# Kernel optimization log

Hardware: AMD Instinct MI355X
Metric: run time of the kernel (lower is better)

The kernel has to match this reference:

```python
"""Hybrid bidirectional encoder layer: a multi-head latent attention branch and a differential attention branch run in parallel on the same pre-RMSNormed input.

Each branch output is multiplied by its own SiLU gate path, projected to D_MODEL, and merged with per-channel sigmoid gates computed from the input. One output projection and a residual add follow. 16 learned meta tokens are prepended before the first layer and dropped at the end.

Inputs:  x (BATCH, SEQ, D_MODEL) float32, plus parameters (see setup_inputs).
Output:  (BATCH, SEQ, D_MODEL).
"""
import math
import jax, jax.numpy as jnp
from jax import lax
import numpy as np

D_MODEL = 2048
BATCH = 8
SEQ = 2048
DEPTH = 1

N_META = 16
Q_BLOCK = 128
EPS = 1e-6

MLA_HEADS = 16
MLA_Q_RANK = 768
MLA_KV_RANK = 512
MLA_NOPE = 128
MLA_ROPE = 64
MLA_V = 128
MLA_QK = MLA_NOPE + MLA_ROPE
MLA_WIDTH = MLA_HEADS * MLA_V
ROPE_THETA = 10000.0

DIFF_HEADS = 8
DIFF_QK = 128
DIFF_V = 2 * DIFF_QK
DIFF_WIDTH = DIFF_HEADS * DIFF_V
DIFF_QK_WIDTH = DIFF_HEADS * 2 * DIFF_QK

REL_BUCKETS = 32
REL_MAX_DIST = 128

IN_SPLITS = (MLA_Q_RANK, MLA_KV_RANK, MLA_ROPE, MLA_WIDTH,
             DIFF_QK_WIDTH, DIFF_QK_WIDTH, DIFF_WIDTH, DIFF_WIDTH,
             D_MODEL, D_MODEL)
IN_WIDTH = sum(IN_SPLITS)


def rmsnorm(x, g):
    xf = x.astype(jnp.float32)
    y = xf * lax.rsqrt(jnp.mean(xf * xf, axis=-1, keepdims=True) + EPS)
    return (y * g.astype(jnp.float32)).astype(x.dtype)


def apply_rope(x, pos):
    half = x.shape[-1] // 2
    inv = ROPE_THETA ** (-jnp.arange(half, dtype=jnp.float32) / half)
    ang = pos.astype(jnp.float32)[:, None] * inv[None, :]
    cos = jnp.cos(ang)[None, :, None, :]
    sin = jnp.sin(ang)[None, :, None, :]
    x1 = x[..., :half].astype(jnp.float32)
    x2 = x[..., half:].astype(jnp.float32)
    out = jnp.concatenate([x1 * cos - x2 * sin, x2 * cos + x1 * sin], axis=-1)
    return out.astype(x.dtype)


def t5_bucket(rel):
    nb = REL_BUCKETS // 2
    max_exact = nb // 2
    ret = jnp.where(rel > 0, nb, 0)
    n = jnp.abs(rel)
    nf = jnp.maximum(n, 1).astype(jnp.float32)
    large = max_exact + (jnp.log(nf / max_exact) / math.log(REL_MAX_DIST / max_exact)
                         * (nb - max_exact)).astype(jnp.int32)
    large = jnp.minimum(large, nb - 1)
    return ret + jnp.where(n < max_exact, n, large)


def _to_blocks(t, n_blk):
    pad = n_blk * Q_BLOCK - t.shape[1]
    t = jnp.pad(t, [(0, 0), (0, pad)] + [(0, 0)] * (t.ndim - 2))
    t = t.reshape((t.shape[0], n_blk, Q_BLOCK) + t.shape[2:])
    return jnp.moveaxis(t, 1, 0)


def _from_blocks(o, L):
    o = jnp.moveaxis(o, 0, 1)
    o = o.reshape((o.shape[0], -1) + o.shape[3:])
    return o[:, :L]


def mla_attention(q, k, v):
    L = q.shape[1]
    n_blk = -(-L // Q_BLOCK)
    scale = MLA_QK ** -0.5

    def body(qb):
        s = jnp.einsum("bqhd,bkhd->bhqk", qb, k, preferred_element_type=jnp.float32) * scale
        p = jax.nn.softmax(s, axis=-1).astype(v.dtype)
        return jnp.einsum("bhqk,bkhd->bqhd", p, v)

    return _from_blocks(lax.map(body, _to_blocks(q, n_blk)), L)


def diff_attention(q1, q2, k1, k2, v, lam, rel_bias):
    L = q1.shape[1]
    n_blk = -(-L // Q_BLOCK)
    scale = DIFF_QK ** -0.5
    kpos = jnp.arange(L, dtype=jnp.int32)
    qpos_blocks = jnp.arange(n_blk * Q_BLOCK, dtype=jnp.int32).reshape(n_blk, Q_BLOCK)

    def body(args):
        q1b, q2b, qpos = args
        bias = rel_bias[t5_bucket(kpos[None, :] - qpos[:, None])]
        bias = jnp.transpose(bias, (2, 0, 1)).astype(jnp.float32)[None]
        s1 = jnp.einsum("bqhd,bkhd->bhqk", q1b, k1, preferred_element_type=jnp.float32) * scale + bias
        s2 = jnp.einsum("bqhd,bkhd->bhqk", q2b, k2, preferred_element_type=jnp.float32) * scale + bias
        a = jax.nn.softmax(s1, axis=-1) - lam * jax.nn.softmax(s2, axis=-1)
        return jnp.einsum("bhqk,bkhd->bqhd", a.astype(v.dtype), v)

    out = lax.map(body, (_to_blocks(q1, n_blk), _to_blocks(q2, n_blk), qpos_blocks))
    return _from_blocks(out, L)


def hybrid_layer(h, pos, rel_bias, norm_in, w_in, q_a_norm, kv_a_norm, w_uq, w_ukv,
                 mla_q_norm, mla_k_norm, diff_q_norm, diff_k_norm, diff_lambda,
                 diff_subln, w_branch_a, w_branch_b, w_out, layer_idx):
    B, L, _ = h.shape
    u = rmsnorm(h, norm_in)
    proj = u @ w_in
    split_at = [int(i) for i in np.cumsum(IN_SPLITS)[:-1]]
    c_q, c_kv, k_rope, z_a, q_d, k_d, v_d, z_b, g_a, g_b = jnp.split(proj, split_at, axis=-1)

    q = (rmsnorm(c_q, q_a_norm) @ w_uq).reshape(B, L, MLA_HEADS, MLA_QK)
    kv = (rmsnorm(c_kv, kv_a_norm) @ w_ukv).reshape(B, L, MLA_HEADS, MLA_NOPE + MLA_V)
    k_nope, v_a = kv[..., :MLA_NOPE], kv[..., MLA_NOPE:]
    k_r = jnp.broadcast_to(k_rope[:, :, None, :], (B, L, MLA_HEADS, MLA_ROPE))
    k = jnp.concatenate([k_nope, k_r], axis=-1)
    q = rmsnorm(q, mla_q_norm)
    k = rmsnorm(k, mla_k_norm)
    q = jnp.concatenate([q[..., :MLA_NOPE], apply_rope(q[..., MLA_NOPE:], pos)], axis=-1)
    k = jnp.concatenate([k[..., :MLA_NOPE], apply_rope(k[..., MLA_NOPE:], pos)], axis=-1)
    o_a = mla_attention(q, k, v_a).reshape(B, L, MLA_WIDTH) * jax.nn.silu(z_a)

    q_d = rmsnorm(q_d.reshape(B, L, DIFF_HEADS, 2, DIFF_QK), diff_q_norm)
    k_d = rmsnorm(k_d.reshape(B, L, DIFF_HEADS, 2, DIFF_QK), diff_k_norm)
    v_d = v_d.reshape(B, L, DIFF_HEADS, DIFF_V)
    lam_init = 0.8 - 0.6 * math.exp(-0.3 * layer_idx)
    lv = diff_lambda.astype(jnp.float32)
    lam = jnp.exp(jnp.sum(lv[0] * lv[1])) - jnp.exp(jnp.sum(lv[2] * lv[3])) + lam_init
    o_b = diff_attention(q_d[..., 0, :], q_d[..., 1, :], k_d[..., 0, :], k_d[..., 1, :],
                         v_d, lam, rel_bias)
    o_b = rmsnorm(o_b, diff_subln) * (1.0 - lam_init)
    o_b = o_b.reshape(B, L, DIFF_WIDTH) * jax.nn.silu(z_b)

    m = jax.nn.sigmoid(g_a) * (o_a @ w_branch_a) + jax.nn.sigmoid(g_b) * (o_b @ w_branch_b)
    return h + m @ w_out


def setup_inputs(seed: int = 0) -> dict:
    key = jax.random.key(seed)
    ks = jax.random.split(key, 18)
    f32 = jnp.float32

    def nrm(k, shape, scale):
        return jax.random.normal(k, shape, f32) * scale

    def gain(k, shape):
        return 1.0 + 0.02 * jax.random.normal(k, shape, f32)

    Lr = DEPTH
    return {
        "x": nrm(ks[0], (BATCH, SEQ, D_MODEL), 1.0),
        "meta_tokens": nrm(ks[1], (N_META, D_MODEL), 1.0),
        "rel_bias": nrm(ks[2], (REL_BUCKETS, DIFF_HEADS), 0.5),
        "norm_in": gain(ks[3], (Lr, D_MODEL)),
        "w_in": nrm(ks[4], (Lr, D_MODEL, IN_WIDTH), D_MODEL ** -0.5),
        "q_a_norm": gain(ks[5], (Lr, MLA_Q_RANK)),
        "kv_a_norm": gain(ks[6], (Lr, MLA_KV_RANK)),
        "w_uq": nrm(ks[7], (Lr, MLA_Q_RANK, MLA_HEADS * MLA_QK), MLA_Q_RANK ** -0.5),
        "w_ukv": nrm(ks[8], (Lr, MLA_KV_RANK, MLA_HEADS * (MLA_NOPE + MLA_V)), MLA_KV_RANK ** -0.5),
        "mla_q_norm": gain(ks[9], (Lr, MLA_QK)),
        "mla_k_norm": gain(ks[10], (Lr, MLA_QK)),
        "diff_q_norm": gain(ks[11], (Lr, DIFF_QK)),
        "diff_k_norm": gain(ks[12], (Lr, DIFF_QK)),
        "diff_lambda": nrm(ks[13], (Lr, 4, DIFF_QK), 0.1),
        "diff_subln": gain(ks[14], (Lr, DIFF_V)),
        "w_branch_a": nrm(ks[15], (Lr, MLA_WIDTH, D_MODEL), MLA_WIDTH ** -0.5),
        "w_branch_b": nrm(ks[16], (Lr, DIFF_WIDTH, D_MODEL), DIFF_WIDTH ** -0.5),
        "w_out": nrm(ks[17], (Lr, D_MODEL, D_MODEL), D_MODEL ** -0.5),
    }


def reference(x, meta_tokens, rel_bias, norm_in, w_in, q_a_norm, kv_a_norm, w_uq, w_ukv,
              mla_q_norm, mla_k_norm, diff_q_norm, diff_k_norm, diff_lambda, diff_subln,
              w_branch_a, w_branch_b, w_out):
    B = x.shape[0]
    meta = jnp.broadcast_to(meta_tokens[None].astype(x.dtype), (B, N_META, x.shape[-1]))
    h = jnp.concatenate([meta, x], axis=1)
    pos = jnp.arange(h.shape[1], dtype=jnp.int32)
    for l in range(DEPTH):
        h = hybrid_layer(h, pos, rel_bias, norm_in[l], w_in[l], q_a_norm[l], kv_a_norm[l],
                         w_uq[l], w_ukv[l], mla_q_norm[l], mla_k_norm[l], diff_q_norm[l],
                         diff_k_norm[l], diff_lambda[l], diff_subln[l], w_branch_a[l],
                         w_branch_b[l], w_out[l], l)
    return h[:, N_META:]
```

## Files before the change

kernel.hip:

```cpp
#include <hip/hip_runtime.h>
#include <hip/hip_cooperative_groups.h>
#include <math.h>
#include <stdint.h>
#include <cstdio>
namespace mk {
namespace cg = cooperative_groups;
#define LAS __attribute__((address_space(3)))
typedef unsigned short bf16;
typedef short bf16x8 __attribute__((ext_vector_type(8)));
typedef short s16x4 __attribute__((ext_vector_type(4)));
typedef float f32x4 __attribute__((ext_vector_type(4)));
typedef float f32x2 __attribute__((ext_vector_type(2)));
typedef float f32x16 __attribute__((ext_vector_type(16)));
typedef unsigned u32x4 __attribute__((ext_vector_type(4)));
typedef unsigned u32x2 __attribute__((ext_vector_type(2)));
typedef __bf16 bf16x2_t __attribute__((ext_vector_type(2)));
typedef __attribute__((address_space(1))) float GF;

constexpr int DM = 2048, NBATCH = 8, SEQ = 2048, NMETA = 16;
constexpr int HB = 4, MH = HB * SEQ, MHK = MH + 256;
constexpr int NIN = 15872;
constexpr int INW = 15680;
constexpr float EPS = 1e-6f, LOG2E = 1.4426950408889634f;
constexpr float QS_MLA = 0.07216878364870322f * LOG2E;
// ... 487 lines not shown
        return false;
    }
};
struct SchedP5 {
    TileOrder T; const char* MB; const char* WO;
    __device__ __forceinline__ bool next(int i, Unit& u) const {
        int pm, pn; if (!T.tile(i, pm, pn)) return false;
        u.pm = pm; u.pn = pn; u.kind = 0; u.A = MB + (size_t)pm * 256 * 2048 * 2; u.B = WO + (size_t)pn * 256 * 2048 * 2; return true;
    }
};

constexpr float NEGBIG = -1e30f;
constexpr float THR_L2 = 8.f * LOG2E;
template <int NCB> __device__ __forceinline__ int v_st(int k, int c) { const int kk = (k & ~0xC) | ((k & 4) << 1) | ((k & 8) >> 1); return ((kk >> 3) * NCB + (c >> 5)) * 512 + ((kk & 7) * 32 + (c & 31)) * 2; }
__device__ __forceinline__ int v_rd_base(int lane) { return ((lane & 3) << 3) | (((lane >> 2) & 3) << 6) | (((lane >> 4) & 1) << 5) | (((lane >> 5) & 1) << 8); }
template <int OFF> __device__ __forceinline__ s16x4 tr_read(int vb) { s16x4 r; asm volatile("ds_read_b64_tr_b16 %0, %1 offset:%2" : "=&v"(r) : "v"(vb), "i"(OFF) : "memory"); return r; }
template <int D0, int NCB> __device__ __forceinline__ void pv_one(f32x16& od, int vb, bf16x8 pa0, bf16x8 pa1, bf16x8 pa2, bf16x8 pa3) {
    constexpr int KS = NCB * 1024, HF = NCB * 512;
    const s16x4 l0 = tr_read<D0 * 512 + 0 * KS>(vb), h0 = tr_read<D0 * 512 + 0 * KS + HF>(vb), l1 = tr_read<D0 * 512 + 1 * KS>(vb), h1 = tr_read<D0 * 512 + 1 * KS + HF>(vb);
    const s16x4 l2 = tr_read<D0 * 512 + 2 * KS>(vb), h2 = tr_read<D0 * 512 + 2 * KS + HF>(vb), l3 = tr_read<D0 * 512 + 3 * KS>(vb), h3 = tr_read<D0 * 512 + 3 * KS + HF>(vb);
    asm volatile("s_waitcnt lgkmcnt(0)" ::: "memory"); SBAR();
#define PK(L, H) (bf16x8){L[0], L[1], L[2], L[3], H[0], H[1], H[2], H[3]}
    od = __builtin_amdgcn_mfma_f32_32x32x16_bf16(pa0, PK(l0, h0), od, 0, 0, 0);
    od = __builtin_amdgcn_mfma_f32_32x32x16_bf16(pa1, PK(l1, h1), od, 0, 0, 0);
    od = __builtin_amdgcn_mfma_f32_32x32x16_bf16(pa2, PK(l2, h2), od, 0, 0, 0);
    od = __builtin_amdgcn_mfma_f32_32x32x16_bf16(pa3, PK(l3, h3), od, 0, 0, 0);
#undef PK
}
template <int DV> struct PV;
template <> struct PV<128> { static __device__ __forceinline__ void run(f32x16* o, int vb, bf16x8 a, bf16x8 b, bf16x8 c, bf16x8 d) {
    pv_one<0, 4>(o[0], vb, a, b, c, d); pv_one<1, 4>(o[1], vb, a, b, c, d); pv_one<2, 4>(o[2], vb, a, b, c, d); pv_one<3, 4>(o[3], vb, a, b, c, d); } };

template <int DQK, int DV, bool BIAS>
__device__ __forceinline__ void attn_pass(f32x16 (&o)[DV / 32], float& l_out, const bf16* __restrict__ Q, int ldq, const bf16* __restrict__ Kr, const bf16* __restrict__ Km, int ldk,
                                          const bf16* __restrict__ Vr, const bf16* __restrict__ Vm, int ldv, int q0, LAS unsigned char* ldsb) {
    constexpr int CPRK = DQK / 8, NKP = 64 * DQK * 2 / 8192, NVP = 64 * DV * 2 / 8192, KB = 64 * DQK * 2, VB = 64 * DV * 2, ND0 = DV / 32, NQ = DQK / 16, NCB = DV / 32;
    constexpr int GS = 2, NG = NQ / GS;
    const int tid = opaque(threadIdx.x), lane = tid & 63, r32 = lane & 31, hi = lane >> 5; const int wid = __builtin_amdgcn_readfirstlane(tid >> 6);
    char* lds = (char*)ldsb;
    char* K_lds = lds; char* V_lds = lds + 2 * KB;
    float* wsc = (float*)(lds + LDS_WSC) + wid * 64; float* al_l = wsc + 32;
    const float* btab = (const float*)(lds + LDS_BT);
    const int qw0 = q0 + wid * 32;
    bf16x8 qr[NQ];
    { const bf16* Qw = Q + (size_t)(wid * 32 + r32) * ldq + hi * 8;
#pragma unroll
      for (int d0 = 0; d0 < NQ; ++d0) qr[d0] = *(const bf16x8*)(Qw + d0 * 16); }
    const int vb0 = (int)(uintptr_t)V_lds + v_rd_base(lane);
    unsigned ksrc[NKP], vsrc[NVP];
#pragma unroll
    for (int j = 0; j < NKP; ++j) { const int off = 8192 * j + 16 * tid, row = off / (DQK * 2), cpos = (off % (DQK * 2)) >> 4; ksrc[j] = (unsigned)(row * ldk + ((cpos ^ (row & 7)) << 3)); }
#pragma unroll
    for (int j = 0; j < NVP; ++j) { const int off = 8192 * j + 16 * tid, st = off >> 9, kk = (st / NCB) * 8 + ((off & 511) >> 6), c = (st % NCB) * 32 + ((off & 63) >> 1);
        const int k = (kk & ~0xC) | ((kk & 4) << 1) | ((kk & 8) >> 1); vsrc[j] = (unsigned)(k * ldv + c); }
    const unsigned ldsw = (unsigned)wid * 1024u;
#define DMA(t, b) do { const bf16* kp = (t) == 0 ? Km : Kr + (size_t)((t) - 1) * 64 * ldk; const bf16* vp = (t) == 0 ? Vm : Vr + (size_t)((t) - 1) * 64 * ldv; \
        _Pragma("unroll") for (int j = 0; j < NKP; ++j) __builtin_amdgcn_global_load_lds((const unsigned*)(kp + ksrc[j]), (LAS unsigned*)(ldsb + (b) * KB + 8192 * j + ldsw), 16, 0, 0); \
        _Pragma("unroll") for (int j = 0; j < NVP; ++j) __builtin_amdgcn_global_load_lds((const unsigned*)(vp + vsrc[j]), (LAS unsigned*)(ldsb + 2 * KB + (b) * VB + 8192 * j + ldsw), 16, 0, 0); } while (0)
    float m_reg = NEGBIG, l_reg = 0.f;
#pragma unroll
    for (int d = 0; d < ND0; ++d) o[d] = (f32x16){0.f, 0.f, 0.f, 0.f, 0.f, 0.f, 0.f, 0.f, 0.f, 0.f, 0.f, 0.f, 0.f, 0.f, 0.f, 0.f};
#define PK4(P, BASE, OUT) do { unsigned a0 = cvtpk(P[BASE + 0], P[BASE + 1]), a1 = cvtpk(P[BASE + 2], P[BASE + 3]), b0_ = cvtpk(P[BASE + 4], P[BASE + 5]), b1_ = cvtpk(P[BASE + 6], P[BASE + 7]); \
        auto r0 = __builtin_amdgcn_permlane32_swap(a0, b0_, false, false); auto r1 = __builtin_amdgcn_permlane32_swap(a1, b1_, false, false); \
        u32x4 w = {r0[0], r1[0], r0[1], r1[1]}; OUT = __builtin_bit_cast(bf16x8, w); } while (0)
#define LOADK(KF, G_) do { _Pragma("unroll") for (int s_ = 0; s_ < GS; ++s_) { const int cb = (((G_) * GS + s_) * 16 + hi * 8) * 2; \
        KF[2 * s_] = *(const bf16x8*)(Kb + r32 * (DQK * 2) + (cb ^ ((r32 & 7) << 4))); KF[2 * s_ + 1] = *(const bf16x8*)(Kb + (32 + r32) * (DQK * 2) + (cb ^ ((r32 & 7) << 4))); } } while (0)
#define MMAK(KF, G_) do { _Pragma("unroll") for (int s_ = 0; s_ < GS; ++s_) { \
        p0 = __builtin_amdgcn_mfma_f32_32x32x16_bf16(KF[2 * s_], qr[(G_) * GS + s_], p0, 0, 0, 0); p1 = __builtin_amdgcn_mfma_f32_32x32x16_bf16(KF[2 * s_ + 1], qr[(G_) * GS + s_], p1, 0, 0, 0); } } while (0)
#define STEP(META_, TR_, B_) do { \
        f32x16 p0, p1; \
        if (META_) { \
            _Pragma("unroll") for (int r = 0; r < 16; ++r) { p1[r] = NEGBIG; \
                if (r < 8) { if (BIAS) { int idx = crow(r, hi) - NMETA - (qw0 + r32) + 128; idx = idx < 0 ? 0 : idx; p0[r] = btab[idx]; } else p0[r] = 0.f; } \
                else p0[r] = NEGBIG; } \
        } else if (BIAS) { \
            const int d = 64 * (TR_) - qw0; \
            if (d <= -154 || d >= 122) { const float bv = btab[d < 0 ? 0 : 256]; \
                _Pragma("unroll") for (int r = 0; r < 16; ++r) { p0[r] = bv; p1[r] = bv; } } \
            else { \
                _Pragma("unroll") for (int r = 0; r < 16; ++r) { int i0 = d + crow(r, hi) - r32 + 128, i1 = i0 + 32; \
                    i0 = i0 < 0 ? 0 : (i0 > 256 ? 256 : i0); i1 = i1 < 0 ? 0 : (i1 > 256 ? 256 : i1); p0[r] = btab[i0]; p1[r] = btab[i1]; } } \
        } else { \
            _Pragma("unroll") for (int r = 0; r < 16; ++r) { p0[r] = 0.f; p1[r] = 0.f; } \
        } \
        { const char* Kb = K_lds + (B_) * KB; bf16x8 kfa[2 * GS], kfb[2 * GS]; \
          LOADK(kfa, 0); \
          _Pragma("unroll") for (int g = 0; g < NG; g += 2) { \
              SBAR(); if (g + 1 < NG) LOADK(kfb, g + 1); MMAK(kfa, g); \
              SBAR(); if (g + 2 < NG) LOADK(kfa, g + 2); if (g + 1 < NG) MMAK(kfb, g + 1); } } \
        float pmax = p0[0]; \
        _Pragma("unroll") for (int r = 1; r < 16; ++r) pmax = fmaxf(pmax, p0[r]); \
        _Pragma("unroll") for (int r = 0; r < 16; ++r) pmax = fmaxf(pmax, p1[r]); \
        { auto rr = __builtin_amdgcn_permlane32_swap(__float_as_uint(pmax), __float_as_uint(pmax), false, false); pmax = fmaxf(__uint_as_float(rr[0]), __uint_as_float(rr[1])); } \
        float alpha = 1.f; \
        if (!__all(pmax - m_reg <= THR_L2)) { const float mn = fmaxf(m_reg, pmax); alpha = __builtin_amdgcn_exp2f(m_reg - mn); m_reg = mn; \
            if (hi == 0) al_l[r32] = alpha; asm volatile("s_waitcnt lgkmcnt(0)" ::: "memory"); \
            _Pragma("unroll") for (int d = 0; d < ND0; ++d) \
                _Pragma("unroll") for (int r = 0; r < 16; ++r) o[d][r] *= al_l[crow(r, hi)]; } \
        float ps = 0.f; \
        _Pragma("unroll") for (int r = 0; r < 16; ++r) { p0[r] = __builtin_amdgcn_exp2f(p0[r] - m_reg); ps += p0[r]; } \
        _Pragma("unroll") for (int r = 0; r < 16; ++r) { p1[r] = __builtin_amdgcn_exp2f(p1[r] - m_reg); ps += p1[r]; } \
        { auto rr = __builtin_amdgcn_permlane32_swap(__float_as_uint(ps), __float_as_uint(ps), false, false); ps = __uint_as_float(rr[0]) + __uint_as_float(rr[1]); } \
        l_reg = l_reg * alpha + ps; \
        bf16x8 pa0, pa1, pa2, pa3; \
        PK4(p0, 0, pa0); PK4(p0, 8, pa1); PK4(p1, 0, pa2); PK4(p1, 8, pa3); \
        SBAR(); \
        PV<DV>::run(o, vb0 + (B_) * VB, pa0, pa1, pa2, pa3); } while (0)
#define XSTEP(META_, TR_, B_) STEP(META_, TR_, B_)
    DMA(0, 0); __syncthreads();
    DMA(1, 1); XSTEP(true, 0, 0); __syncthreads();
#pragma unroll 1
    for (int t = 1; t < 33; t += 2) {
        DMA(t + 1, 0); XSTEP(false, t - 1, 1); __syncthreads();
        if (t + 2 < 33) DMA(t + 2, 1);
        XSTEP(false, t, 0); __syncthreads();
    }
#undef XSTEP
#undef STEP
#undef PK4
#undef LOADK
#undef MMAK
#undef DMA
    l_out = l_reg;
}

__device__ __forceinline__ void mla_unit(unsigned char* ws, int bl, int h, int qb, LAS unsigned char* ldsb, bool nostore = false) {
    const int tid = opaque(threadIdx.x); int lane = tid & 63, r32 = lane & 31, hi = lane >> 5; const int wid = __builtin_amdgcn_readfirstlane(tid >> 6);
    char* lds = (char*)ldsb; float* wsc = (float*)(lds + LDS_WSC) + wid * 64;
    const size_t rb = (size_t)bl * SEQ; const int q0 = qb * 256;
    const bf16* QM = (const bf16*)(wsp(ws, WS_QM)); const bf16* KM = (const bf16*)(wsp(ws, WS_KM)); const bf16* VM = (const bf16*)(wsp(ws, WS_VM));
    f32x16 o[4]; float l;
    attn_pass<192, 128, false>(o, l, QM + (rb + q0) * 3072 + h * 192, 3072, KM + rb * 3072 + h * 192, KM + (size_t)MH * 3072 + h * 192, 3072,
                               VM + rb * 2048 + h * 128, VM + (size_t)MH * 2048 + h * 128, 2048, q0, ldsb);
    lane = opaque(lane); r32 = lane & 31; hi = lane >> 5;
    if (hi == 0) wsc[r32] = l; LDS_WAIT();
    bf16* stg = (bf16*)(lds + wid * 8192);
#pragma unroll
    for (int r = 0; r < 16; ++r) { const float rl = __builtin_amdgcn_rcpf(wsc[crow(r, hi)]); const int orow = crow(r, hi);
#pragma unroll
        for (int d0 = 0; d0 < 4; ++d0) { const unsigned w = cvtpk(o[d0][r] * rl, 0.f); stg[orow * 128 + d0 * 32 + r32] = (bf16)(w & 0xffffu); } }
    LDS_WAIT();
    bf16* zp = (bf16*)(wsp(ws, WS_ZA)) + (rb + q0 + wid * 32 + (lane >> 4)) * 2048 + h * 128 + (lane & 15) * 8; const bf16* sp = stg + (lane >> 4) * 128 + (lane & 15) * 8;
#pragma unroll
    for (int i = 0; i < 8; ++i, zp += 4 * 2048, sp += 4 * 128) { asm volatile("" : "+v"(zp));
        const u32x4 s = *(const u32x4*)sp; const u32x4 z = *(const u32x4*)zp; u32x4 w;
#pragma unroll
        for (int e = 0; e < 4; ++e) w[e] = cvtpk(bflo(s[e]) * bflo(z[e]), bfhi(s[e]) * bfhi(z[e]));
        if (!nostore) *(u32x4*)zp = w; }
    __syncthreads();
}
__device__ __forceinline__ void diff_unit(unsigned char* ws, float* o1s, const float* subln, int bl, int h, int qb, LAS unsigned char* ldsb, bool nostore = false) {
    const int tid = opaque(threadIdx.x); int lane = tid & 63, r32 = lane & 31, hi = lane >> 5; const int wid = __builtin_amdgcn_readfirstlane(tid >> 6);
    char* lds = (char*)ldsb; float* wsc = (float*)(lds + LDS_WSC) + wid * 64; float* wss = (float*)(lds + LDS_WSS) + wid * 32;
    const size_t rb = (size_t)bl * SEQ; const int q0 = qb * 256;
    const bf16* QD = (const bf16*)(wsp(ws, WS_QD)); const bf16* KD = (const bf16*)(wsp(ws, WS_KD)); const bf16* VD = (const bf16*)(wsp(ws, WS_VD));
    { float* bt = (float*)(lds + LDS_BT); const float* src = (const float*)(wsp(ws, WS_TAB) + TAB_BIAS) + h * 260; for (int i = tid; i < 257; i += NTHREADS) bt[i] = src[i]; }
    __syncthreads();
    const float lam = *(const float*)(wsp(ws, WS_TAB) + TAB_LAM);
#pragma unroll 1
    for (int pass = 0; pass < 4; ++pass) {
        const int mp = pass >> 1, vh = pass & 1;
        f32x16 o[4]; float l;
        attn_pass<128, 128, true>(o, l, QD + (rb + q0) * 2048 + h * 256 + mp * 128, 2048, KD + rb * 2048 + h * 256 + mp * 128, KD + (size_t)MH * 2048 + h * 256 + mp * 128, 2048,
                                  VD + rb * 2048 + h * 256 + vh * 128, VD + (size_t)MH * 2048 + h * 256 + vh * 128, 2048, q0, ldsb);
        lane = opaque(lane); r32 = lane & 31; hi = lane >> 5;
        if (hi == 0) wsc[r32] = l; LDS_WAIT();
        GF* st = (GF*)o1s + ((size_t)blockIdx.x * 8 + wid) * (32 * 256) + vh * 128 + r32;
        if (mp == 0) {
#pragma unroll
            for (int r = 0; r < 16; ++r) { const float rl = __builtin_amdgcn_rcpf(wsc[crow(r, hi)]); GF* sp = st + crow(r, hi) * 256;
#pragma unroll
                for (int d0 = 0; d0 < 4; ++d0) sp[d0 * 32] = o[d0][r] * rl; }
        } else {
#pragma unroll
            for (int r = 0; r < 16; ++r) { const float rl = __builtin_amdgcn_rcpf(wsc[crow(r, hi)]); GF* sp = st + crow(r, hi) * 256; float sq = 0.f;
#pragma unroll
                for (int d0 = 0; d0 < 4; ++d0) { const float y = sp[d0 * 32] - lam * (o[d0][r] * rl); sp[d0 * 32] = y; sq += y * y; }
                sq += __shfl_xor(sq, 1); sq += __shfl_xor(sq, 2); sq += __shfl_xor(sq, 4); sq += __shfl_xor(sq, 8); sq += __shfl_xor(sq, 16);
// ... 95 lines not shown
#define MK_REPEAT -1
#endif
#define MK_REP(n) ((MK_REPEAT == (n)) ? 2 : ((n) == 9 ? 0 : 1))
#define WSL() kws()
template <int half> __device__ __forceinline__ void run_half(LAS unsigned char* lds, const XcdBarrier& xb, int G, int bx, int vcu) {
        unsigned char* ws;
        for (int rep = 0; rep < MK_REP(1); ++rep) { ws = WSL(); if (MK_ON(1)) { SchedP1 S; S.T.init(33, 62, G, bx); S.U = (const char*)kout() + (size_t)64 * 1024 * 1024 + (size_t)half * MH * 2048 * 2; S.Umeta = (const char*)(wsp(ws, WS_UMETA)); S.W = (const char*)(wsp(ws, WS_WIN));
          EpiP1 E{ws, kin(11), kin(12)};
          gemm_phase(lds, 2048, 2048, 32, S, E); } }
        xcd_barrier(xb);
        for (int rep = 0; rep < MK_REP(2); ++rep) { ws = WSL(); if (MK_ON(2)) { SchedP2Q S; S.T.init(32, 16, G, bx); S.CQ = (const char*)(wsp(ws, WS_CQ)); S.W = (const char*)(wsp(ws, WS_WUQ)); EpiP2Q E{ws, kin(9)};
          gemm_phase(lds, 768, 768, 12, S, E); }
        ws = WSL(); if (MK_ON(3)) { SchedP2KV S; S.T.init(33, 16, G, bx); S.CKV = (const char*)(wsp(ws, WS_CKV)); S.W = (const char*)(wsp(ws, WS_WUKV)); EpiP2KV E{ws, kin(10)};
          gemm_phase(lds, 512, 512, 8, S, E); } }
        xcd_barrier(xb);
        for (int rep = 0; rep < MK_REP(3); ++rep) { const bool ns = (rep + 1 < MK_REP(3)); ws = WSL(); { const int x = vcu >> 5, v = vcu & 31;
          float* o1s = half == 0 ? kout() : (float*)(wsp(ws, WS_WIN));
          if (G == 256) {
              if (MK_ON(4)) for (int i = 0; i < 2; ++i) { const int pair = 8 * x + 4 * i + (v >> 3); mla_unit(ws, pair >> 4, pair & 15, v & 7, lds, ns); }
              if (MK_ON(5)) { const int pair = 4 * x + (v >> 3); diff_unit(ws, o1s, kin(14), pair >> 3, pair & 7, v & 7, lds, ns); }
          } else {
              if (MK_ON(4)) for (int uidx = bx; uidx < 512; uidx += G) mla_unit(ws, uidx >> 7, (uidx >> 3) & 15, uidx & 7, lds, ns);
              if (MK_ON(5)) for (int uidx = bx; uidx < 256; uidx += G) diff_unit(ws, o1s, kin(14), uidx >> 6, (uidx >> 3) & 7, uidx & 7, lds, ns);
          } } }
        xcd_barrier(xb);
        for (int rep = 0; rep < MK_REP(6); ++rep) { ws = WSL(); if (MK_ON(6)) { SchedP4 S; S.T.init(32, 8, G, bx); S.OA = (const char*)(wsp(ws, WS_ZA)); S.OB = (const char*)(wsp(ws, WS_ZB)); S.WA = (const char*)(wsp(ws, WS_WA)); S.WB = (const char*)(wsp(ws, WS_WB)); S.dbg = kdbg();
          EpiP4 E{ws, kdbg()}; gemm_phase(lds, 2048, 2048, 32, S, E); } }
        xcd_barrier(xb);
        for (int rep = 0; rep < MK_REP(7); ++rep) { ws = WSL(); if (MK_ON(7)) { SchedP5 S; S.T.init(32, 8, G, bx); S.MB = (const char*)(wsp(ws, WS_MB)); S.WO = (const char*)(wsp(ws, WS_WO));
          EpiP5 E{kin(0) + (size_t)half * MH * DM, kout() + (size_t)half * MH * DM}; gemm_phase(lds, 2048, 2048, 32, S, E); } }
    }
__global__ void __launch_bounds__(NTHREADS, 2) mega(Params p) {
    extern __shared__ __attribute__((aligned(16))) unsigned char lds_raw[];
    LAS unsigned char* lds = (LAS unsigned char*)lds_raw;
    cg::grid_group grid = cg::this_grid();
    const int G = gridDim.x, bx = blockIdx.x; const int vcu = (G % 8 == 0) ? (bx % 8) * (G / 8) + bx / 8 : bx;
    if (threadIdx.x < 2) ((LAS unsigned*)(lds + LDS_MISC))[threadIdx.x] = 0u;
    __syncthreads();
    const XcdBarrier xb = xcd_barrier_post((unsigned*)(kws() + WS_CTL) + 4096, (volatile LAS unsigned*)(lds + LDS_MISC));
    for (int rep = 0; rep < MK_REP(0); ++rep) { if (MK_ON(0)) p0_prologue(lds, vcu, G); }
    grid.sync();
    for (int rep = 0; rep < MK_REP(9); ++rep) xcd_barrier(xb);
    run_half<0>(lds, xb, G, bx, vcu);
    run_half<1>(lds, xb, G, bx, vcu);
}
}
extern "C" void kernel_launch(void* const* d_in, const int* in_sizes, int n_in, void* d_out, int out_size, void* d_ws, size_t ws_size, hipStream_t stream) {
    static int grid_blocks = 0;
    if (!grid_blocks) {
        int dev = 0, cus = 0, per_cu = 0;
        (void)hipGetDevice(&dev);
        (void)hipDeviceGetAttribute(&cus, hipDeviceAttributeMultiprocessorCount, dev);
        (void)hipFuncSetAttribute((const void*)mk::mega, hipFuncAttributeMaxDynamicSharedMemorySize, mk::LDS_BYTES);
        (void)hipOccupancyMaxActiveBlocksPerMultiprocessor(&per_cu, (const void*)mk::mega, mk::NTHREADS, mk::LDS_BYTES);
        if (per_cu < 1) per_cu = 1;
        grid_blocks = cus * per_cu;
        if (ws_size < mk::WS_CTL + mk::CTL_BYTES) { fprintf(stderr, "kernel_launch: workspace too small: %zu < %zu\n", ws_size, (size_t)mk::WS_END); grid_blocks = -1; }
    }
    if (grid_blocks < 0) return;
// ... 9 lines not shown
```

Baseline: 3.003 ms.

## Triple-buffer attention K/V, fold max-shift into MFMA init, remap blocks by XCD

Reworks the attention inner loop to use three rotating K/V LDS buffers, so the DMA for tile t+2 is issued inside the current step. This replaces the previous two-buffer scheme that needed a full __syncthreads between steps. The online softmax now subtracts the running max through the MFMA accumulator init (negm) and rescales only when the max grows past a threshold. The K swizzle changes for DQK=128, and V reads use the ds_read_tr builtin with software-pipelined loads. Block indices are also re-ranked per XCD using an atomic counter for better locality, at the cost of extra LDS pressure, more register use and more complex synchronization.

```diff
diff --git a/kernel.hip b/kernel.hip
--- a/kernel.hip
+++ b/kernel.hip
@@ -525,31 +525,30 @@
 constexpr float THR_L2 = 8.f * LOG2E;
 template <int NCB> __device__ __forceinline__ int v_st(int k, int c) { const int kk = (k & ~0xC) | ((k & 4) << 1) | ((k & 8) >> 1); return ((kk >> 3) * NCB + (c >> 5)) * 512 + ((kk & 7) * 32 + (c & 31)) * 2; }
 __device__ __forceinline__ int v_rd_base(int lane) { return ((lane & 3) << 3) | (((lane >> 2) & 3) << 6) | (((lane >> 4) & 1) << 5) | (((lane >> 5) & 1) << 8); }
-template <int OFF> __device__ __forceinline__ s16x4 tr_read(int vb) { s16x4 r; asm volatile("ds_read_b64_tr_b16 %0, %1 offset:%2" : "=&v"(r) : "v"(vb), "i"(OFF) : "memory"); return r; }
-template <int D0, int NCB> __device__ __forceinline__ void pv_one(f32x16& od, int vb, bf16x8 pa0, bf16x8 pa1, bf16x8 pa2, bf16x8 pa3) {
+typedef short v4i16_t __attribute__((ext_vector_type(4)));
+typedef LAS const char* lds_cptr;
+__device__ __forceinline__ s16x4 vtr(lds_cptr p) { return __builtin_bit_cast(s16x4, __builtin_amdgcn_ds_read_tr16_b64_v4i16((LAS v4i16_t*)p)); }
+template <int NCB> __device__ __forceinline__ void pv_all(f32x16* o, lds_cptr vp, bf16x8 pa0, bf16x8 pa1, bf16x8 pa2, bf16x8 pa3) {
     constexpr int KS = NCB * 1024, HF = NCB * 512;
-    const s16x4 l0 = tr_read<D0 * 512 + 0 * KS>(vb), h0 = tr_read<D0 * 512 + 0 * KS + HF>(vb), l1 = tr_read<D0 * 512 + 1 * KS>(vb), h1 = tr_read<D0 * 512 + 1 * KS + HF>(vb);
-    const s16x4 l2 = tr_read<D0 * 512 + 2 * KS>(vb), h2 = tr_read<D0 * 512 + 2 * KS + HF>(vb), l3 = tr_read<D0 * 512 + 3 * KS>(vb), h3 = tr_read<D0 * 512 + 3 * KS + HF>(vb);
-    asm volatile("s_waitcnt lgkmcnt(0)" ::: "memory"); SBAR();
+#pragma unroll
+    for (int d0 = 0; d0 < NCB; ++d0) {
+        const s16x4 l0 = vtr(vp + d0 * 512 + 0 * KS), h0 = vtr(vp + d0 * 512 + 0 * KS + HF), l1 = vtr(vp + d0 * 512 + 1 * KS), h1 = vtr(vp + d0 * 512 + 1 * KS + HF);
+        const s16x4 l2 = vtr(vp + d0 * 512 + 2 * KS), h2 = vtr(vp + d0 * 512 + 2 * KS + HF), l3 = vtr(vp + d0 * 512 + 3 * KS), h3 = vtr(vp + d0 * 512 + 3 * KS + HF);
 #define PK(L, H) (bf16x8){L[0], L[1], L[2], L[3], H[0], H[1], H[2], H[3]}
-    od = __builtin_amdgcn_mfma_f32_32x32x16_bf16(pa0, PK(l0, h0), od, 0, 0, 0);
-    od = __builtin_amdgcn_mfma_f32_32x32x16_bf16(pa1, PK(l1, h1), od, 0, 0, 0);
-    od = __builtin_amdgcn_mfma_f32_32x32x16_bf16(pa2, PK(l2, h2), od, 0, 0, 0);
-    od = __builtin_amdgcn_mfma_f32_32x32x16_bf16(pa3, PK(l3, h3), od, 0, 0, 0);
+        o[d0] = __builtin_amdgcn_mfma_f32_32x32x16_bf16(pa0, PK(l0, h0), o[d0], 0, 0, 0);
+        o[d0] = __builtin_amdgcn_mfma_f32_32x32x16_bf16(pa1, PK(l1, h1), o[d0], 0, 0, 0);
+        o[d0] = __builtin_amdgcn_mfma_f32_32x32x16_bf16(pa2, PK(l2, h2), o[d0], 0, 0, 0);
+        o[d0] = __builtin_amdgcn_mfma_f32_32x32x16_bf16(pa3, PK(l3, h3), o[d0], 0, 0, 0);
 #undef PK
-}
-template <int DV> struct PV;
-template <> struct PV<128> { static __device__ __forceinline__ void run(f32x16* o, int vb, bf16x8 a, bf16x8 b, bf16x8 c, bf16x8 d) {
-    pv_one<0, 4>(o[0], vb, a, b, c, d); pv_one<1, 4>(o[1], vb, a, b, c, d); pv_one<2, 4>(o[2], vb, a, b, c, d); pv_one<3, 4>(o[3], vb, a, b, c, d); } };
-
-template <int DQK, int DV, bool BIAS>
+    }
+}
+
+template <int DQK, int DV, bool BIAS, int VAR = 0>
 __device__ __forceinline__ void attn_pass(f32x16 (&o)[DV / 32], float& l_out, const bf16* __restrict__ Q, int ldq, const bf16* __restrict__ Kr, const bf16* __restrict__ Km, int ldk,
                                           const bf16* __restrict__ Vr, const bf16* __restrict__ Vm, int ldv, int q0, LAS unsigned char* ldsb) {
-    constexpr int CPRK = DQK / 8, NKP = 64 * DQK * 2 / 8192, NVP = 64 * DV * 2 / 8192, KB = 64 * DQK * 2, VB = 64 * DV * 2, ND0 = DV / 32, NQ = DQK / 16, NCB = DV / 32;
-    constexpr int GS = 2, NG = NQ / GS;
+    constexpr int NKP = 64 * DQK * 2 / 8192, NVP = 64 * DV * 2 / 8192, KB = 64 * DQK * 2, VB = 64 * DV * 2, ND0 = DV / 32, NQ = DQK / 16, NCB = DV / 32;
     const int tid = opaque(threadIdx.x), lane = tid & 63, r32 = lane & 31, hi = lane >> 5; const int wid = __builtin_amdgcn_readfirstlane(tid >> 6);
     char* lds = (char*)ldsb;
-    char* K_lds = lds; char* V_lds = lds + 2 * KB;
     float* wsc = (float*)(lds + LDS_WSC) + wid * 64; float* al_l = wsc + 32;
     const float* btab = (const float*)(lds + LDS_BT);
     const int qw0 = q0 + wid * 32;
@@ -557,91 +556,125 @@
     { const bf16* Qw = Q + (size_t)(wid * 32 + r32) * ldq + hi * 8;
 #pragma unroll
       for (int d0 = 0; d0 < NQ; ++d0) qr[d0] = *(const bf16x8*)(Qw + d0 * 16); }
-    const int vb0 = (int)(uintptr_t)V_lds + v_rd_base(lane);
+    const lds_cptr vp0 = (lds_cptr)ldsb + 3 * KB + v_rd_base(lane);
+#define KXW(row) ((DQK == 128) ? ((row) & 15) : (((row) >> 1) & 7))
+    constexpr int NKO = (DQK == 128) ? 8 : 4;
+    int koff[NKO];
+#pragma unroll
+    for (int d0 = 0; d0 < NKO; ++d0) koff[d0] = r32 * (DQK * 2) + (((2 * d0 + hi) ^ KXW(r32)) << 4);
+#define KOFF(d0) (koff[(d0) % NKO] + ((d0) / NKO) * (NKO * 32))
     unsigned ksrc[NKP], vsrc[NVP];
 #pragma unroll
-    for (int j = 0; j < NKP; ++j) { const int off = 8192 * j + 16 * tid, row = off / (DQK * 2), cpos = (off % (DQK * 2)) >> 4; ksrc[j] = (unsigned)(row * ldk + ((cpos ^ (row & 7)) << 3)); }
+    for (int j = 0; j < NKP; ++j) { const int off = 8192 * j + 16 * tid, row = off / (DQK * 2), cpos = (off % (DQK * 2)) >> 4; ksrc[j] = (unsigned)(row * ldk + ((cpos ^ KXW(row)) << 3)); }
 #pragma unroll
     for (int j = 0; j < NVP; ++j) { const int off = 8192 * j + 16 * tid, st = off >> 9, kk = (st / NCB) * 8 + ((off & 511) >> 6), c = (st % NCB) * 32 + ((off & 63) >> 1);
         const int k = (kk & ~0xC) | ((kk & 4) << 1) | ((kk & 8) >> 1); vsrc[j] = (unsigned)(k * ldv + c); }
     const unsigned ldsw = (unsigned)wid * 1024u;
-#define DMA(t, b) do { const bf16* kp = (t) == 0 ? Km : Kr + (size_t)((t) - 1) * 64 * ldk; const bf16* vp = (t) == 0 ? Vm : Vr + (size_t)((t) - 1) * 64 * ldv; \
-        _Pragma("unroll") for (int j = 0; j < NKP; ++j) __builtin_amdgcn_global_load_lds((const unsigned*)(kp + ksrc[j]), (LAS unsigned*)(ldsb + (b) * KB + 8192 * j + ldsw), 16, 0, 0); \
-        _Pragma("unroll") for (int j = 0; j < NVP; ++j) __builtin_amdgcn_global_load_lds((const unsigned*)(vp + vsrc[j]), (LAS unsigned*)(ldsb + 2 * KB + (b) * VB + 8192 * j + ldsw), 16, 0, 0); } while (0)
-    float m_reg = NEGBIG, l_reg = 0.f;
+#define DMA_K(t, KO_) do { const bf16* kp = (t) == 0 ? Km : Kr + (size_t)((VAR == 1 ? ((t) & 1) + 1 : (t)) - 1) * 64 * ldk; \
+        _Pragma("unroll") for (int j = 0; j < NKP; ++j) __builtin_amdgcn_global_load_lds((const unsigned*)(kp + ksrc[j]), (LAS unsigned*)(ldsb + (KO_) + 8192 * j + ldsw), 16, 0, 0); } while (0)
+#define DMA_V(t, VO_) do { const bf16* vp = (t) == 0 ? Vm : Vr + (size_t)((VAR == 1 ? ((t) & 1) + 1 : (t)) - 1) * 64 * ldv; \
+        _Pragma("unroll") for (int j = 0; j < NVP; ++j) __builtin_amdgcn_global_load_lds((const unsigned*)(vp + vsrc[j]), (LAS unsigned*)(ldsb + 3 * KB + (VO_) + 8192 * j + ldsw), 16, 0, 0); } while (0)
+#define WAITBAR_N() do { if (VAR == 2) asm volatile("s_waitcnt vmcnt(%0) lgkmcnt(0)" :: "n"(NKP + NVP) : "memory"); else if (VAR == 3) asm volatile("s_waitcnt lgkmcnt(0)\n\ts_barrier" ::: "memory"); else asm volatile("s_waitcnt vmcnt(%0) lgkmcnt(0)\n\ts_barrier" :: "n"(NKP + NVP) : "memory"); } while (0)
+#define WAITBAR_0() do { if (VAR == 2) asm volatile("s_waitcnt vmcnt(0) lgkmcnt(0)" ::: "memory"); else asm volatile("s_waitcnt vmcnt(0) lgkmcnt(0)\n\ts_barrier" ::: "memory"); } while (0)
+    float mhat = 0.f, l_reg = 0.f, ccur = 0.f;
+    f32x16 negm;
+#pragma unroll
+    for (int r = 0; r < 16; ++r) negm[r] = 0.f;
 #pragma unroll
     for (int d = 0; d < ND0; ++d) o[d] = (f32x16){0.f, 0.f, 0.f, 0.f, 0.f, 0.f, 0.f, 0.f, 0.f, 0.f, 0.f, 0.f, 0.f, 0.f, 0.f, 0.f};
 #define PK4(P, BASE, OUT) do { unsigned a0 = cvtpk(P[BASE + 0], P[BASE + 1]), a1 = cvtpk(P[BASE + 2], P[BASE + 3]), b0_ = cvtpk(P[BASE + 4], P[BASE + 5]), b1_ = cvtpk(P[BASE + 6], P[BASE + 7]); \
         auto r0 = __builtin_amdgcn_permlane32_swap(a0, b0_, false, false); auto r1 = __builtin_amdgcn_permlane32_swap(a1, b1_, false, false); \
         u32x4 w = {r0[0], r1[0], r0[1], r1[1]}; OUT = __builtin_bit_cast(bf16x8, w); } while (0)
-#define LOADK(KF, G_) do { _Pragma("unroll") for (int s_ = 0; s_ < GS; ++s_) { const int cb = (((G_) * GS + s_) * 16 + hi * 8) * 2; \
-        KF[2 * s_] = *(const bf16x8*)(Kb + r32 * (DQK * 2) + (cb ^ ((r32 & 7) << 4))); KF[2 * s_ + 1] = *(const bf16x8*)(Kb + (32 + r32) * (DQK * 2) + (cb ^ ((r32 & 7) << 4))); } } while (0)
-#define MMAK(KF, G_) do { _Pragma("unroll") for (int s_ = 0; s_ < GS; ++s_) { \
-        p0 = __builtin_amdgcn_mfma_f32_32x32x16_bf16(KF[2 * s_], qr[(G_) * GS + s_], p0, 0, 0, 0); p1 = __builtin_amdgcn_mfma_f32_32x32x16_bf16(KF[2 * s_ + 1], qr[(G_) * GS + s_], p1, 0, 0, 0); } } while (0)
-#define STEP(META_, TR_, B_) do { \
+#define LOADV(VV, D0) do { _Pragma("unroll") for (int ks_ = 0; ks_ < 4; ++ks_) { VV[2 * ks_] = vtr(vp_ + (D0) * 512 + ks_ * (NCB * 1024)); VV[2 * ks_ + 1] = vtr(vp_ + (D0) * 512 + ks_ * (NCB * 1024) + NCB * 512); } } while (0)
+#define VFRAG(VV, ks_) (bf16x8){VV[2 * (ks_)][0], VV[2 * (ks_)][1], VV[2 * (ks_)][2], VV[2 * (ks_)][3], VV[2 * (ks_) + 1][0], VV[2 * (ks_) + 1][1], VV[2 * (ks_) + 1][2], VV[2 * (ks_) + 1][3]}
+#define MMAV(VV, D0) do { o[D0] = __builtin_amdgcn_mfma_f32_32x32x16_bf16(pa0, VFRAG(VV, 0), o[D0], 0, 0, 0); if (VAR != 7) { o[D0] = __builtin_amdgcn_mfma_f32_32x32x16_bf16(pa1, VFRAG(VV, 1), o[D0], 0, 0, 0); \
+        o[D0] = __builtin_amdgcn_mfma_f32_32x32x16_bf16(pa2, VFRAG(VV, 2), o[D0], 0, 0, 0); o[D0] = __builtin_amdgcn_mfma_f32_32x32x16_bf16(pa3, VFRAG(VV, 3), o[D0], 0, 0, 0); } else { asm volatile("" :: "v"(VV[2]), "v"(VV[3]), "v"(VV[4]), "v"(VV[5]), "v"(VV[6]), "v"(VV[7]), "v"(pa1), "v"(pa2), "v"(pa3)); } } while (0)
+#define STEP(MODE_, TR_, KO_, VO_, DMA_STMT) do { \
         f32x16 p0, p1; \
-        if (META_) { \
-            _Pragma("unroll") for (int r = 0; r < 16; ++r) { p1[r] = NEGBIG; \
-                if (r < 8) { if (BIAS) { int idx = crow(r, hi) - NMETA - (qw0 + r32) + 128; idx = idx < 0 ? 0 : idx; p0[r] = btab[idx]; } else p0[r] = 0.f; } \
-                else p0[r] = NEGBIG; } \
+        bool cinit = true;        \
+        if ((MODE_) == 0) { cinit = false; \
+            float neg_ = NEGBIG, zer_ = 0.f; asm volatile("" : "+v"(neg_), "+v"(zer_)); \
+            _Pragma("unroll") for (int r = 0; r < 16; ++r) { p1[r] = neg_; \
+                if (r < 8) { if (BIAS) { int idx = crow(r, hi) - NMETA - (qw0 + r32) + 128; idx = idx < 0 ? 0 : idx; p0[r] = btab[idx]; } else p0[r] = zer_; } \
+                else p0[r] = neg_; } \
         } else if (BIAS) { \
             const int d = 64 * (TR_) - qw0; \
-            if (d <= -154 || d >= 122) { const float bv = btab[d < 0 ? 0 : 256]; \
-                _Pragma("unroll") for (int r = 0; r < 16; ++r) { p0[r] = bv; p1[r] = bv; } } \
-            else { \
-                _Pragma("unroll") for (int r = 0; r < 16; ++r) { int i0 = d + crow(r, hi) - r32 + 128, i1 = i0 + 32; \
-                    i0 = i0 < 0 ? 0 : (i0 > 256 ? 256 : i0); i1 = i1 < 0 ? 0 : (i1 > 256 ? 256 : i1); p0[r] = btab[i0]; p1[r] = btab[i1]; } } \
-        } else { \
-            _Pragma("unroll") for (int r = 0; r < 16; ++r) { p0[r] = 0.f; p1[r] = 0.f; } \
+            if (d <= -154 || d >= 122) { const float cn = btab[d < 0 ? 0 : 256] - mhat; \
+                if (__any(cn != ccur)) { ccur = cn; _Pragma("unroll") for (int r = 0; r < 16; ++r) negm[r] = cn; } } \
+            else { cinit = false; const int ib = d + 4 * hi - r32 + 128; \
+                _Pragma("unroll") for (int r = 0; r < 16; ++r) { int i0 = ib + (r & 3) + 8 * (r >> 2), i1 = i0 + 32; \
+                    i0 = i0 < 0 ? 0 : (i0 > 256 ? 256 : i0); i1 = i1 < 0 ? 0 : (i1 > 256 ? 256 : i1); p0[r] = btab[i0] - mhat; p1[r] = btab[i1] - mhat; \
+                    if ((r & 3) == 3) asm volatile("" ::: "memory"); } } \
         } \
-        { const char* Kb = K_lds + (B_) * KB; bf16x8 kfa[2 * GS], kfb[2 * GS]; \
-          LOADK(kfa, 0); \
-          _Pragma("unroll") for (int g = 0; g < NG; g += 2) { \
-              SBAR(); if (g + 1 < NG) LOADK(kfb, g + 1); MMAK(kfa, g); \
-              SBAR(); if (g + 2 < NG) LOADK(kfa, g + 2); if (g + 1 < NG) MMAK(kfb, g + 1); } } \
-        float pmax = p0[0]; \
-        _Pragma("unroll") for (int r = 1; r < 16; ++r) pmax = fmaxf(pmax, p0[r]); \
-        _Pragma("unroll") for (int r = 0; r < 16; ++r) pmax = fmaxf(pmax, p1[r]); \
-        { auto rr = __builtin_amdgcn_permlane32_swap(__float_as_uint(pmax), __float_as_uint(pmax), false, false); pmax = fmaxf(__uint_as_float(rr[0]), __uint_as_float(rr[1])); } \
-        float alpha = 1.f; \
-        if (!__all(pmax - m_reg <= THR_L2)) { const float mn = fmaxf(m_reg, pmax); alpha = __builtin_amdgcn_exp2f(m_reg - mn); m_reg = mn; \
-            if (hi == 0) al_l[r32] = alpha; asm volatile("s_waitcnt lgkmcnt(0)" ::: "memory"); \
-            _Pragma("unroll") for (int d = 0; d < ND0; ++d) \
-                _Pragma("unroll") for (int r = 0; r < 16; ++r) o[d][r] *= al_l[crow(r, hi)]; } \
+        { const LAS char* Kb = (const LAS char*)ldsb + (KO_); bf16x8 kp[3][2]; \
+          kp[0][0] = *(const LAS bf16x8*)(Kb + KOFF(0)); kp[0][1] = *(const LAS bf16x8*)(Kb + KOFF(0) + 32 * (DQK * 2)); \
+          kp[1][0] = *(const LAS bf16x8*)(Kb + KOFF(1)); kp[1][1] = *(const LAS bf16x8*)(Kb + KOFF(1) + 32 * (DQK * 2)); \
+          _Pragma("unroll") for (int d0 = 0; d0 < NQ; ++d0) { \
+              SBAR(); \
+              if (d0 + 2 < NQ) { if (VAR != 6) { kp[(d0 + 2) % 3][0] = *(const LAS bf16x8*)(Kb + KOFF(d0 + 2)); kp[(d0 + 2) % 3][1] = *(const LAS bf16x8*)(Kb + KOFF(d0 + 2) + 32 * (DQK * 2)); } else { kp[(d0 + 2) % 3][0] = kp[d0 % 3][0]; kp[(d0 + 2) % 3][1] = kp[d0 % 3][1]; } } \
+              if (d0 == 0 && cinit) { p0 = __builtin_amdgcn_mfma_f32_32x32x16_bf16(kp[0][0], qr[0], negm, 0, 0, 0); p1 = __builtin_amdgcn_mfma_f32_32x32x16_bf16(kp[0][1], qr[0], negm, 0, 0, 0); } \
+              else if (VAR != 7 || d0 == 0) { p0 = __builtin_amdgcn_mfma_f32_32x32x16_bf16(kp[d0 % 3][0], qr[d0], p0, 0, 0, 0); p1 = __builtin_amdgcn_mfma_f32_32x32x16_bf16(kp[d0 % 3][1], qr[d0], p1, 0, 0, 0); } \
+              else { asm volatile("" :: "v"(kp[d0 % 3][0]), "v"(kp[d0 % 3][1])); } } \
+          SBAR(); } \
+        const lds_cptr vp_ = vp0 + (VO_); s16x4 va[8], vb[8]; \
+        LOADV(va, 0); SBAR(); \
+        DMA_STMT; SBAR(); \
+          \
+        float rm = fmaxf(fmaxf(p0[0], p0[1]), p1[0]); \
+        _Pragma("unroll") for (int r = 2; r < 16; r += 2) rm = fmaxf(fmaxf(rm, p0[r]), p0[r + 1]); \
+        _Pragma("unroll") for (int r = 1; r < 16; r += 2) rm = fmaxf(fmaxf(rm, p1[r]), p1[(r + 1) & 15]); \
+        { auto rr = __builtin_amdgcn_permlane32_swap(__float_as_uint(rm), __float_as_uint(rm), false, false); rm = fmaxf(__uint_as_float(rr[0]), __uint_as_float(rr[1])); } \
+        if ((MODE_) == 0 || __builtin_expect(__any(rm > THR_L2), 0)) { \
+            const float dl = (MODE_) == 0 ? rm : fmaxf(rm, 0.f); mhat += dl; ccur -= dl; \
+            _Pragma("unroll") for (int r = 0; r < 16; ++r) { p0[r] -= dl; p1[r] -= dl; negm[r] = ccur; } \
+            if ((MODE_) != 0) { const float f = __builtin_amdgcn_exp2f(-dl); l_reg *= f; \
+                if (hi == 0) al_l[r32] = f; asm volatile("s_waitcnt lgkmcnt(0)" ::: "memory"); \
+                _Pragma("unroll") for (int d = 0; d < ND0; ++d) _Pragma("unroll") for (int r = 0; r < 16; ++r) o[d][r] *= al_l[crow(r, hi)]; } } \
         float ps = 0.f; \
-        _Pragma("unroll") for (int r = 0; r < 16; ++r) { p0[r] = __builtin_amdgcn_exp2f(p0[r] - m_reg); ps += p0[r]; } \
-        _Pragma("unroll") for (int r = 0; r < 16; ++r) { p1[r] = __builtin_amdgcn_exp2f(p1[r] - m_reg); ps += p1[r]; } \
+        if (VAR != 4) { \
+        _Pragma("unroll") for (int r = 0; r < 16; ++r) { p0[r] = __builtin_amdgcn_exp2f(p0[r]); ps += p0[r]; } \
+        _Pragma("unroll") for (int r = 0; r < 16; ++r) { p1[r] = __builtin_amdgcn_exp2f(p1[r]); ps += p1[r]; } } \
         { auto rr = __builtin_amdgcn_permlane32_swap(__float_as_uint(ps), __float_as_uint(ps), false, false); ps = __uint_as_float(rr[0]) + __uint_as_float(rr[1]); } \
-        l_reg = l_reg * alpha + ps; \
+        l_reg += ps; \
         bf16x8 pa0, pa1, pa2, pa3; \
         PK4(p0, 0, pa0); PK4(p0, 8, pa1); PK4(p1, 0, pa2); PK4(p1, 8, pa3); \
-        SBAR(); \
-        PV<DV>::run(o, vb0 + (B_) * VB, pa0, pa1, pa2, pa3); } while (0)
-#define XSTEP(META_, TR_, B_) STEP(META_, TR_, B_)
-    DMA(0, 0); __syncthreads();
-    DMA(1, 1); XSTEP(true, 0, 0); __syncthreads();
+        if (VAR != 5) { \
+        _Pragma("unroll") for (int d0 = 0; d0 < NCB; d0 += 2) { \
+            SBAR(); if (d0 + 1 < NCB) LOADV(vb, d0 + 1); MMAV(va, d0); \
+            SBAR(); if (d0 + 2 < NCB) LOADV(va, d0 + 2); if (d0 + 1 < NCB) MMAV(vb, d0 + 1); } \
+        } else { asm volatile("" :: "v"(pa0), "v"(pa1), "v"(pa2), "v"(pa3), "v"(va[0]), "v"(va[7])); } \
+        SBAR(); } while (0)
+    int kc = 0, kn = KB, kf = 2 * KB, vc = 0, vn = VB, vf = 2 * VB;
+#define ROT() do { const int a_ = kc; kc = kn; kn = kf; kf = a_; const int b_ = vc; vc = vn; vn = vf; vf = b_; } while (0)
+    DMA_K(0, 0); DMA_V(0, 0); DMA_K(1, KB); DMA_V(1, VB); WAITBAR_0();
+    STEP(0, 0, kc, vc, { DMA_K(2, kf); DMA_V(2, vf); }); WAITBAR_N(); ROT();
 #pragma unroll 1
-    for (int t = 1; t < 33; t += 2) {
-        DMA(t + 1, 0); XSTEP(false, t - 1, 1); __syncthreads();
-        if (t + 2 < 33) DMA(t + 2, 1);
-        XSTEP(false, t, 0); __syncthreads();
-    }
-#undef XSTEP
+    for (int t = 1; t <= 30; ++t) { STEP(1, t - 1, kc, vc, { if (VAR != 3) { DMA_K(t + 2, kf); DMA_V(t + 2, vf); } }); WAITBAR_N(); ROT(); }
+    STEP(1, 30, kc, vc, {}); WAITBAR_0(); ROT();
+    STEP(1, 31, kc, vc, {});
+    __syncthreads();
+#undef ROT
 #undef STEP
+#undef LOADV
+#undef VFRAG
+#undef MMAV
+#undef KXW
+#undef KOFF
 #undef PK4
-#undef LOADK
-#undef MMAK
-#undef DMA
+#undef DMA_K
+#undef DMA_V
+#undef WAITBAR_N
+#undef WAITBAR_0
     l_out = l_reg;
 }
 
-__device__ __forceinline__ void mla_unit(unsigned char* ws, int bl, int h, int qb, LAS unsigned char* ldsb, bool nostore = false) {
+template <int VAR = 0> __device__ __forceinline__ void mla_unit(unsigned char* ws, int bl, int h, int qb, LAS unsigned char* ldsb, bool nostore = false) {
     const int tid = opaque(threadIdx.x); int lane = tid & 63, r32 = lane & 31, hi = lane >> 5; const int wid = __builtin_amdgcn_readfirstlane(tid >> 6);
     char* lds = (char*)ldsb; float* wsc = (float*)(lds + LDS_WSC) + wid * 64;
     const size_t rb = (size_t)bl * SEQ; const int q0 = qb * 256;
     const bf16* QM = (const bf16*)(wsp(ws, WS_QM)); const bf16* KM = (const bf16*)(wsp(ws, WS_KM)); const bf16* VM = (const bf16*)(wsp(ws, WS_VM));
     f32x16 o[4]; float l;
-    attn_pass<192, 128, false>(o, l, QM + (rb + q0) * 3072 + h * 192, 3072, KM + rb * 3072 + h * 192, KM + (size_t)MH * 3072 + h * 192, 3072,
+    attn_pass<192, 128, false, VAR>(o, l, QM + (rb + q0) * 3072 + h * 192, 3072, KM + rb * 3072 + h * 192, KM + (size_t)MH * 3072 + h * 192, 3072,
                                VM + rb * 2048 + h * 128, VM + (size_t)MH * 2048 + h * 128, 2048, q0, ldsb);
     lane = opaque(lane); r32 = lane & 31; hi = lane >> 5;
     if (hi == 0) wsc[r32] = l; LDS_WAIT();
@@ -660,7 +693,7 @@
         if (!nostore) *(u32x4*)zp = w; }
     __syncthreads();
 }
-__device__ __forceinline__ void diff_unit(unsigned char* ws, float* o1s, const float* subln, int bl, int h, int qb, LAS unsigned char* ldsb, bool nostore = false) {
+template <int VAR = 0> __device__ __forceinline__ void diff_unit(unsigned char* ws, float* o1s, const float* subln, int bl, int h, int qb, LAS unsigned char* ldsb, bool nostore = false) {
     const int tid = opaque(threadIdx.x); int lane = tid & 63, r32 = lane & 31, hi = lane >> 5; const int wid = __builtin_amdgcn_readfirstlane(tid >> 6);
     char* lds = (char*)ldsb; float* wsc = (float*)(lds + LDS_WSC) + wid * 64; float* wss = (float*)(lds + LDS_WSS) + wid * 32;
     const size_t rb = (size_t)bl * SEQ; const int q0 = qb * 256;
@@ -672,7 +705,7 @@
     for (int pass = 0; pass < 4; ++pass) {
         const int mp = pass >> 1, vh = pass & 1;
         f32x16 o[4]; float l;
-        attn_pass<128, 128, true>(o, l, QD + (rb + q0) * 2048 + h * 256 + mp * 128, 2048, KD + rb * 2048 + h * 256 + mp * 128, KD + (size_t)MH * 2048 + h * 256 + mp * 128, 2048,
+        attn_pass<128, 128, true, VAR>(o, l, QD + (rb + q0) * 2048 + h * 256 + mp * 128, 2048, KD + rb * 2048 + h * 256 + mp * 128, KD + (size_t)MH * 2048 + h * 256 + mp * 128, 2048,
                                   VD + rb * 2048 + h * 256 + vh * 128, VD + (size_t)MH * 2048 + h * 256 + vh * 128, 2048, q0, ldsb);
         lane = opaque(lane); r32 = lane & 31; hi = lane >> 5;
         if (hi == 0) wsc[r32] = l; LDS_WAIT();
@@ -798,11 +831,17 @@
         ws = WSL(); if (MK_ON(3)) { SchedP2KV S; S.T.init(33, 16, G, bx); S.CKV = (const char*)(wsp(ws, WS_CKV)); S.W = (const char*)(wsp(ws, WS_WUKV)); EpiP2KV E{ws, kin(10)};
           gemm_phase(lds, 512, 512, 8, S, E); } }
         xcd_barrier(xb);
-        for (int rep = 0; rep < MK_REP(3); ++rep) { const bool ns = (rep + 1 < MK_REP(3)); ws = WSL(); { const int x = vcu >> 5, v = vcu & 31;
+        for (int rep = 0; rep < ((MK_REPEAT >= 3 && MK_REPEAT <= 5) ? 2 : 1); ++rep) { const bool ns = (rep == 0) && (MK_REPEAT >= 3 && MK_REPEAT <= 5); const bool do_mla = !ns || MK_REPEAT != 5, do_diff = !ns || MK_REPEAT != 4; ws = WSL(); { const int x = vcu >> 5, v = vcu & 31;
           float* o1s = half == 0 ? kout() : (float*)(wsp(ws, WS_WIN));
           if (G == 256) {
-              if (MK_ON(4)) for (int i = 0; i < 2; ++i) { const int pair = 8 * x + 4 * i + (v >> 3); mla_unit(ws, pair >> 4, pair & 15, v & 7, lds, ns); }
-              if (MK_ON(5)) { const int pair = 4 * x + (v >> 3); diff_unit(ws, o1s, kin(14), pair >> 3, pair & 7, v & 7, lds, ns); }
+#ifdef MK_VARIANT
+              if (ns) { if (do_mla) for (int i = 0; i < 2; ++i) { const int pair = 8 * x + 4 * i + (v >> 3); mla_unit<MK_VARIANT>(ws, pair >> 4, pair & 15, v & 7, lds, true); }
+                        if (do_diff) { const int pair = 4 * x + (v >> 3); diff_unit<MK_VARIANT>(ws, o1s, kin(14), pair >> 3, pair & 7, v & 7, lds, true); } } else
+#endif
+              {
+              if (MK_ON(4) && do_mla) for (int i = 0; i < 2; ++i) { const int pair = 8 * x + 4 * i + (v >> 3); mla_unit(ws, pair >> 4, pair & 15, v & 7, lds, ns); }
+              if (MK_ON(5) && do_diff) { const int pair = 4 * x + (v >> 3); diff_unit(ws, o1s, kin(14), pair >> 3, pair & 7, v & 7, lds, ns); }
+              }
           } else {
               if (MK_ON(4)) for (int uidx = bx; uidx < 512; uidx += G) mla_unit(ws, uidx >> 7, (uidx >> 3) & 15, uidx & 7, lds, ns);
               if (MK_ON(5)) for (int uidx = bx; uidx < 256; uidx += G) diff_unit(ws, o1s, kin(14), uidx >> 6, (uidx >> 3) & 7, uidx & 7, lds, ns);
@@ -819,14 +858,23 @@
     LAS unsigned char* lds = (LAS unsigned char*)lds_raw;
     cg::grid_group grid = cg::this_grid();
     const int G = gridDim.x, bx = blockIdx.x; const int vcu = (G % 8 == 0) ? (bx % 8) * (G / 8) + bx / 8 : bx;
-    if (threadIdx.x < 2) ((LAS unsigned*)(lds + LDS_MISC))[threadIdx.x] = 0u;
+    if (threadIdx.x < 4) ((LAS unsigned*)(lds + LDS_MISC))[threadIdx.x] = 0u;
     __syncthreads();
     const XcdBarrier xb = xcd_barrier_post((unsigned*)(kws() + WS_CTL) + 4096, (volatile LAS unsigned*)(lds + LDS_MISC));
+    { unsigned* xr = (unsigned*)(kws() + WS_CTL) + 8192;
+      if (threadIdx.x == 0) ((LAS unsigned*)(lds + LDS_MISC))[2] = xb_add(&xr[64 * (xb.x & 15)], 1u); }
     for (int rep = 0; rep < MK_REP(0); ++rep) { if (MK_ON(0)) p0_prologue(lds, vcu, G); }
     grid.sync();
     for (int rep = 0; rep < MK_REP(9); ++rep) xcd_barrier(xb);
-    run_half<0>(lds, xb, G, bx, vcu);
-    run_half<1>(lds, xb, G, bx, vcu);
+    int lb = bx;
+    { unsigned* xr = (unsigned*)(kws() + WS_CTL) + 8192; bool ok = (G % 8 == 0) && xb.x < 8u;
+      for (int j = 0; j < 8; ++j) ok = ok && (xb_ld(&xr[64 * j]) == (unsigned)(G / 8));
+      const int rank = (int)((volatile LAS unsigned*)(lds + LDS_MISC))[2];
+      if (ok) lb = rank * 8 + (int)xb.x; }
+    lb = __builtin_amdgcn_readfirstlane(lb);
+    const int vcu2 = (G % 8 == 0) ? (lb % 8) * (G / 8) + lb / 8 : lb;
+    run_half<0>(lds, xb, G, lb, vcu2);
+    run_half<1>(lds, xb, G, lb, vcu2);
 }
 }
 extern "C" void kernel_launch(void* const* d_in, const int* in_sizes, int n_in, void* d_out, int out_size, void* d_ws, size_t ws_size, hipStream_t stream) {
```

Measured after the change: 2.901 ms. 3.4% less time.
